# Performance work log

Hardware: AMD Instinct MI355X
Metric: run time of the kernel (lower is better)

## Reference

```python
import math
import jax
import jax.numpy as jnp
from jax import lax
import numpy as np

D_MODEL = 2048
BATCH = 4
SEQ = 4096
DEPTH = 2

GRID_W = 64
CTX_LEN = 256

DN_ALPHA = (2 * DEPTH) ** 0.25
DN_BETA = (8 * DEPTH) ** -0.25
N_SUB = 3
N_MOD = 3 * N_SUB
FFN_HALF = 0.5
D_FF = 5632
LN_EPS = 1e-5
RMS_EPS = 1e-6

BRANCH_W = D_MODEL // 2
N_BRANCH = 3

ATT_DH = 64
ATT_DV = 2 * ATT_DH
ATT_HEADS = BRANCH_W // ATT_DV
ATT_QK_W = ATT_HEADS * 2 * ATT_DH
ATT_BLOCK = 128
ROPE_BASE = 10000.0
ROPE_FREQS = ATT_DH // 4
LAMBDA_INIT_BASE = 0.8
LAMBDA_INIT_SPAN = 0.6
LAMBDA_INIT_RATE = 0.3

SSD_P = 64
SSD_HEADS = BRANCH_W // SSD_P
SSD_GROUPS = 4
SSD_HPG = SSD_HEADS // SSD_GROUPS
SSD_N = 128
SSD_CONV = 5
SSD_CHUNK = 128
SSD_INNER = SSD_HEADS * SSD_P
SSD_BC_W = SSD_GROUPS * SSD_N
SSD_XBC_W = SSD_INNER + 2 * SSD_BC_W
SSD_NORM_GROUP = SSD_INNER // SSD_GROUPS

S5_CH = BRANCH_W
S5_GROUP_CH = 16
S5_GROUPS = S5_CH // S5_GROUP_CH
S5_N = 64

IN_SPLITS = (ATT_QK_W, ATT_QK_W, ATT_HEADS * ATT_DV, SSD_INNER, SSD_XBC_W,
             2 * SSD_HEADS, S5_CH, N_BRANCH * D_MODEL)
IN_COLS = sum(IN_SPLITS)


def split_cols(t, sizes):
    cuts = [int(v) for v in np.cumsum(sizes)[:-1]]
    return jnp.split(t, cuts, axis=-1)


def flip_time(t, direction):
    return jnp.flip(t, axis=1) if direction else t


def layer_norm(t, g, b):
    tf = t.astype(jnp.float32)
    mu = jnp.mean(tf, axis=-1, keepdims=True)
    var = jnp.mean(jnp.square(tf - mu), axis=-1, keepdims=True)
    return ((tf - mu) * lax.rsqrt(var + LN_EPS) * g + b).astype(t.dtype)


def rms_norm(t, w):
    tf = t.astype(jnp.float32)
    return (tf * lax.rsqrt(jnp.mean(jnp.square(tf), axis=-1, keepdims=True) + RMS_EPS) * w).astype(t.dtype)


def swiglu(h, w1, w3, w2):
    return (jax.nn.silu(h @ w1) * (h @ w3)) @ w2


def adaln(m, j):
    return m[..., 3 * j, :], m[..., 3 * j + 1, :], m[..., 3 * j + 2, :]


def modulate(t, shift, scale):
    return t * (1.0 + scale) + shift


def post_norm(t, update, g, b):
    return layer_norm(DN_ALPHA * t + update, g, b)


def half_ffn(t, m, j, w1, w3, w2, g, b):
    shift, scale, gate = adaln(m, j)
    return post_norm(t, FFN_HALF * gate * swiglu(modulate(t, shift, scale), w1, w3, w2), g, b)


def axial_rope_tables(seq_len):
    rows = seq_len // GRID_W
    row = jnp.repeat(jnp.arange(rows), GRID_W)
    col = jnp.tile(jnp.arange(GRID_W), rows)
    inv = ROPE_BASE ** (-jnp.arange(ROPE_FREQS, dtype=jnp.float32) / ROPE_FREQS)
    ang = jnp.stack([row[:, None] * inv, col[:, None] * inv], axis=1)
    return jnp.cos(ang), jnp.sin(ang)


def apply_axial_rope(t, cos, sin):
    tr = t.astype(jnp.float32).reshape(*t.shape[:-1], 2, 2, ROPE_FREQS)
    t1, t2 = tr[..., 0, :], tr[..., 1, :]
    cs, sn = cos[:, None, None], sin[:, None, None]
    out = jnp.stack([t1 * cs - t2 * sn, t2 * cs + t1 * sn], axis=-2)
    return out.reshape(t.shape).astype(t.dtype)


def diff_attention(q, k, v, qc, kc, vc, lam_vec, subln_w, lam_init):
    bsz, seq = q.shape[:2]
    cos, sin = axial_rope_tables(seq)
    q = apply_axial_rope(q, cos, sin)
    k = apply_axial_rope(k, cos, sin)
    lv = lam_vec.astype(jnp.float32)
    lam = jnp.exp(jnp.sum(lv[0] * lv[1])) - jnp.exp(jnp.sum(lv[2] * lv[3])) + lam_init
    k_all = jnp.concatenate([kc, k], axis=1)
    v_all = jnp.concatenate([vc, v], axis=1)

    def attend(qb, kk, vv):
        s = jnp.einsum('bqhjd,bkhjd->bhjqk', qb, kk, preferred_element_type=jnp.float32) * (ATT_DH ** -0.5)
        p = jax.nn.softmax(s, axis=-1)
        a = p[:, :, 0] - lam * p[:, :, 1]
        return jnp.einsum('bhqk,bkhe->bqhe', a.astype(vv.dtype), vv)

    n_blk = seq // ATT_BLOCK
    q_blocks = q.reshape(bsz, n_blk, ATT_BLOCK, ATT_HEADS, 2, ATT_DH).swapaxes(0, 1)
    o = lax.map(lambda qb: attend(qb, k_all, v_all), q_blocks)
    o = o.swapaxes(0, 1).reshape(bsz, seq, ATT_HEADS, ATT_DV)
    oc = attend(qc, kc, vc)

    def heads_out(t):
        return (rms_norm(t, subln_w) * (1.0 - lam_init)).reshape(*t.shape[:2], ATT_HEADS * ATT_DV)

    return heads_out(o), heads_out(oc)


def dwconv_centred(u, w, b):
    out = lax.conv_general_dilated(
        u, w[:, None, :].astype(u.dtype), window_strides=(1,),
        padding=((SSD_CONV // 2, SSD_CONV // 2),),
        dimension_numbers=('NWC', 'WIO', 'NWC'), feature_group_count=u.shape[-1])
    return out + b.astype(u.dtype)


def ssd_chunked(xs, dt, a, bm, cm, h0):
    bsz, T, G, E, P = xs.shape
    N = bm.shape[-1]
    L = SSD_CHUNK
    nc = T // L
    f32 = jnp.float32
    xdt = (xs.astype(f32) * dt[..., None]).reshape(bsz, nc, L, G, E, P)
    bc = bm.astype(f32).reshape(bsz, nc, L, G, N)
    cc = cm.astype(f32).reshape(bsz, nc, L, G, N)
    da = (dt * a).reshape(bsz, nc, L, G, E).transpose(0, 1, 3, 4, 2)
    da_cs = jnp.cumsum(da, axis=-1)
    seg = da_cs[..., :, None] - da_cs[..., None, :]
    lower = jnp.tril(jnp.ones((L, L), dtype=bool))
    decay = jnp.where(lower, jnp.exp(jnp.where(lower, seg, 0.0)), 0.0)
    cb = jnp.einsum('bclgn,bcsgn->bcgls', cc, bc)
    y_diag = jnp.einsum('bcgels,bcsgep->bclgep', cb[:, :, :, None] * decay, xdt)
    to_end = jnp.exp(da_cs[..., -1:] - da_cs).transpose(0, 1, 4, 2, 3)
    states = jnp.einsum('bclgn,bclgep->bcgepn', bc, xdt * to_end[..., None])
    chunk_decay = jnp.exp(da_cs[..., -1])

    def carry_step(h, inp):
        dec, st = inp
        return h * dec[..., None, None] + st, h

    h_last, h_prev = lax.scan(carry_step, h0.astype(f32),
                              (chunk_decay.swapaxes(0, 1), states.swapaxes(0, 1)))
    h_prev = h_prev.swapaxes(0, 1)
    from_start = jnp.exp(da_cs).transpose(0, 1, 4, 2, 3)[..., None]
    y_off = jnp.einsum('bclgn,bcgepn->bclgep', cc, h_prev) * from_start
    return (y_diag + y_off).reshape(bsz, T, G, E, P), h_last


def mamba2_mixer(z, xbc, dt, zc, xbcc, dtc, conv_w, conv_b, a_log, dt_bias, d_skip, norm_w):
    f32 = jnp.float32
    a = -jnp.exp(a_log.astype(f32)).reshape(2, SSD_GROUPS, SSD_HPG)
    dsk = d_skip.astype(f32).reshape(SSD_GROUPS, SSD_HPG, 1)

    def prep(xbc_t, dt_t):
        bsz, T = xbc_t.shape[:2]
        xbc_t = jax.nn.silu(dwconv_centred(xbc_t, conv_w, conv_b))
        xs, bm, cm = split_cols(xbc_t, (SSD_INNER, SSD_BC_W, SSD_BC_W))
        xs = xs.reshape(bsz, T, SSD_GROUPS, SSD_HPG, SSD_P)
        bm = bm.reshape(bsz, T, SSD_GROUPS, SSD_N)
        cm = cm.reshape(bsz, T, SSD_GROUPS, SSD_N)
        dts = jax.nn.softplus(dt_t.astype(f32).reshape(bsz, T, 2, SSD_GROUPS, SSD_HPG)
                              + dt_bias.astype(f32).reshape(2, SSD_GROUPS, SSD_HPG))
        return xs, bm, cm, dts

    xs, bm, cm, dts = prep(xbc, dt)
    xsc, bmc, cmc, dtsc = prep(xbcc, dtc)
    y = xs.astype(f32) * dsk
    yc = xsc.astype(f32) * dsk
    h0 = jnp.zeros((xs.shape[0], SSD_GROUPS, SSD_HPG, SSD_P, SSD_N), f32)
    for direction in range(2):
        fl = lambda t: flip_time(t, direction)
        y_c, h_c = ssd_chunked(fl(xsc), fl(dtsc[:, :, direction]), a[direction], fl(bmc), fl(cmc), h0)
        y_l, _ = ssd_chunked(fl(xs), fl(dts[:, :, direction]), a[direction], fl(bm), fl(cm), h_c)
        yc = yc + fl(y_c)
        y = y + fl(y_l)

    def gate_norm(y_t, z_t):
        bsz, T = z_t.shape[:2]
        gated = y_t.reshape(bsz, T, SSD_INNER) * jax.nn.silu(z_t.astype(f32))
        normed = rms_norm(gated.reshape(bsz, T, SSD_GROUPS, SSD_NORM_GROUP),
                          norm_w.reshape(SSD_GROUPS, SSD_NORM_GROUP))
        return normed.reshape(bsz, T, SSD_INNER).astype(z_t.dtype)

    return gate_norm(y, z), gate_norm(yc, zc)


def complex_affine_combine(e1, e2):
    a1r, a1i, b1r, b1i = e1
    a2r, a2i, b2r, b2i = e2
    return (a1r * a2r - a1i * a2i, a1r * a2i + a1i * a2r,
            a2r * b1r - a2i * b1i + b2r, a2r * b1i + a2i * b1r + b2i)


def s5_scan(u, lam_re, lam_im, log_step, b_re, b_im, c_re, c_im, h0_re, h0_im):
    T = u.shape[1]
    step = jnp.exp(log_step)[:, None]
    mag = jnp.exp(lam_re * step)
    ang = lam_im * step
    ab_re, ab_im = mag * jnp.cos(ang), mag * jnp.sin(ang)
    den = lam_re * lam_re + lam_im * lam_im
    k_re = ((ab_re - 1.0) * lam_re + ab_im * lam_im) / den
    k_im = (ab_im * lam_re - (ab_re - 1.0) * lam_im) / den
    bb_re = k_re[..., None] * b_re - k_im[..., None] * b_im
    bb_im = k_re[..., None] * b_im + k_im[..., None] * b_re
    bu_re = jnp.einsum('btgh,gnh->btgn', u, bb_re)
    bu_im = jnp.einsum('btgh,gnh->btgn', u, bb_im)
    a_re = jnp.broadcast_to(ab_re, (1, T) + ab_re.shape)
    a_im = jnp.broadcast_to(ab_im, (1, T) + ab_im.shape)
    p_re, p_im, h_re, h_im = lax.associative_scan(
        complex_affine_combine, (a_re, a_im, bu_re, bu_im), axis=1)
    h_re, h_im = (h_re + p_re * h0_re[:, None] - p_im * h0_im[:, None],
                  h_im + p_re * h0_im[:, None] + p_im * h0_re[:, None])
    y = jnp.einsum('btgn,ghn->btgh', h_re, c_re) - jnp.einsum('btgn,ghn->btgh', h_im, c_im)
    return y, h_re[:, -1], h_im[:, -1]

# ... rest of the reference not shown
```

## Files before the change

### kernel.hip

```cpp
#include <hip/hip_runtime.h>
#include <hip/hip_bf16.h>
#include <cstdio>
#include <cstdint>
#include <cmath>

#ifndef MK_PER_PHASE
#define MK_PER_PHASE 0
#endif

#define LAS __attribute__((address_space(3)))
#define GAS __attribute__((address_space(1)))
typedef unsigned short bf16_t;
typedef short bf16x8 __attribute__((ext_vector_type(8)));
typedef float f32x4 __attribute__((ext_vector_type(4)));
typedef float f32x2 __attribute__((ext_vector_type(2)));
typedef float f32x16 __attribute__((ext_vector_type(16)));
typedef unsigned u32x4 __attribute__((ext_vector_type(4)));
typedef unsigned u32x2 __attribute__((ext_vector_type(2)));
typedef short s16x4 __attribute__((ext_vector_type(4)));

constexpr int NB = 4, SEQ = 4096, CTX = 256, RB = SEQ + CTX  , R = NB * RB  , NPAN = R / 256  , PPB = RB / 256  ;
constexpr int D = 2048, DFF = 5632, N13 = 2 * DFF, NMOD = 9 * D  ;
constexpr int LDP = 13312;
constexpr int NIN = 13568;
// ... 5 lines not shown
constexpr size_t MiB = 1u << 20;
constexpr size_t WS_CTL = 0, CTL_ZERO_BYTES = 1 * MiB;
constexpr size_t WS_MOD = 1 * MiB;
constexpr size_t WS_ROPE = 2 * MiB;
constexpr size_t WS_STATS = 2 * MiB + 65536;
constexpr size_t WS_IDENT = 2 * MiB + 262144;
constexpr size_t WS_MODP = 3 * MiB;
constexpr size_t WS_DT = 15 * MiB;
constexpr size_t WS_H = 18 * MiB;
constexpr size_t WS_HC = WS_H + 68 * MiB;
constexpr size_t WS_HM = 154 * MiB;
constexpr size_t WS_PROJ = 222 * MiB;
constexpr size_t WS_O = 664 * MiB;
constexpr size_t WS_YD = 732 * MiB;
constexpr size_t WS_YS = 800 * MiB;
constexpr size_t WS_W = 868 * MiB;
constexpr size_t W_13 = 0, W_2 = 88 * MiB, W_IN = 132 * MiB, W_B = 185 * MiB, W_O = 197 * MiB, W_GLU = 205 * MiB;
constexpr size_t WS_S5ST = 1075 * MiB;
constexpr size_t WS_S5H = 1143 * MiB;
constexpr size_t WS_S5M = 1183 * MiB;
constexpr size_t WS_S5A = 1207 * MiB;
constexpr size_t WS_GQ0 = WS_O + 34 * MiB, WS_GQ1 = WS_S5ST + 34 * MiB  , WS_GQ2 = 1208 * MiB;
constexpr size_t WS_END = 1242 * MiB;
__device__ __forceinline__ size_t gq_off(int j) { return j == 0 ? WS_GQ0 : (j == 1 ? WS_GQ1 : WS_GQ2); }
constexpr int S5M = 1088;
constexpr int CW_BAR = 4096;

__device__ __forceinline__ unsigned cvt_pk_bf16(float lo, float hi) { unsigned r; asm volatile("v_cvt_pk_bf16_f32 %0, %1, %2" : "=v"(r) : "v"(lo), "v"(hi)); return r; }
__device__ __forceinline__ float bflo(unsigned u) { return __uint_as_float(u << 16); }
__device__ __forceinline__ float bfhi(unsigned u) { return __uint_as_float(u & 0xffff0000u); }
__device__ __forceinline__ float bf1(bf16_t h) { return __uint_as_float((unsigned)h << 16); }
typedef _Float16 h16x2 __attribute__((ext_vector_type(2)));
typedef _Float16 h16x4 __attribute__((ext_vector_type(4)));
__device__ __forceinline__ f32x4 ld_h4(const _Float16* p) { const h16x4 h = *(const h16x4*)p; return (f32x4){(float)h[0], (float)h[1], (float)h[2], (float)h[3]}; }
__device__ __forceinline__ void st_h4(_Float16* p, f32x4 v) { h16x4 h; h[0] = (_Float16)v[0]; h[1] = (_Float16)v[1]; h[2] = (_Float16)v[2]; h[3] = (_Float16)v[3]; *(h16x4*)p = h; }
__device__ __forceinline__ float sigmoidf_(float x) { return __builtin_amdgcn_rcpf(1.0f + __builtin_amdgcn_exp2f(-1.4426950408889634f * x)); }
__device__ __forceinline__ float siluf_(float x) { return x * sigmoidf_(x); }
__device__ __forceinline__ int lane_now() { int l; asm volatile("v_mbcnt_lo_u32_b32 %0, -1, 0\n\tv_mbcnt_hi_u32_b32 %0, -1, %0" : "=v"(l)); return l; }
__device__ __forceinline__ float shx(float v, int m, int lane) { return __int_as_float(__builtin_amdgcn_ds_bpermute((lane ^ m) << 2, __float_as_int(v))); }
__device__ __forceinline__ float wave_sum(float v, int lane) {
#pragma unroll
    for (int o = 1; o < 64; o <<= 1) v += shx(v, o, lane);
    return v;
}
#define LDS_WAIT() asm volatile("s_waitcnt lgkmcnt(0)" ::: "memory")
#define VM_WAIT() asm volatile("s_waitcnt vmcnt(0)" ::: "memory")

namespace pg8 {
constexpr int BM = 256, BK = 64, HALF = 128, HTB = HALF * BK * 2, STAGE_BYTES = 8 * HTB, NXCD = 8, WGM = 8, PPB_ = 17;
__host__ __device__ __forceinline__ int lds_byte(int r, int c) { const int st = (r >> 4) * 2 + (c >> 5), rr = r & 15, cc = c & 31, ob = rr * 64 + cc * 2; return st * 1024 + (ob ^ (((ob >> 9) & 1) << 5)); }
__host__ __device__ __forceinline__ int perm32(int rho) { const int n = rho >> 4, i = rho & 15; return 8 * (i >> 2) + 4 * n + (i & 3); }
__host__ __device__ __forceinline__ void stage_rc(int b, int& R_, int& C_) { const int st = b / 1024, sb = b % 1024, swz = sb ^ (((sb >> 9) & 1) << 5); R_ = (st >> 1) * 16 + swz / 64; C_ = (st & 1) * 32 + (swz % 64) / 2; }

struct Unit { int pm, pn, aux, kt; const char* a; const char* b; };
struct Gemm { int lda, ldb, K; };

__device__ __forceinline__ void xcd_remap(int L, int nM, int nN, int& pm, int& pn) {
    const int nwg = nM * nN; int wgid = L;
    { const int q = nwg / NXCD, r = nwg % NXCD, xcd = wgid % NXCD, off = wgid / NXCD; wgid = (xcd < r ? xcd * (q + 1) : r * (q + 1) + (xcd - r) * q) + off; }
    const int nig = WGM * nN, gid = wgid / nig, fm = gid * WGM, gsz = (nM - fm) < WGM ? (nM - fm) : WGM;
    pm = fm + ((wgid % nig) % gsz); pn = (wgid % nig) / gsz;
}
struct StaticOrder {
    int nM, nN, nwg, G, c, kt, latonly, nctx; const char* A; const char* B; size_t tA, tB;
    __device__ __forceinline__ void init(int nM_, int nN_, int G_, int c_, const void* A_, int lda, const void* B_, int ldb, int K, int latonly_ = 0, int nctx_ = 0) { nM = nM_; nN = nN_; nwg = nM * nN; G = G_; c = c_; kt = K / BK; latonly = latonly_; nctx = nctx_;
        A = (const char*)A_; B = (const char*)B_; tA = (size_t)BM * lda * 2; tB = (size_t)BM * ldb * 2; }
// ... 644 lines not shown
            transpose_item64(w, w + 32, 1024, false, (bf16_t*)(W + W_GLU) + (size_t)(64 * nb) * 1024 + 64 * kb, 1024, scr, F.lane); }
    }
}
__device__ __forceinline__ void mod_partials(const Args& A_, Frame& F) {
    float* MODw = (float*)(F.ws + WS_MOD);
    LAS float* sl = (LAS float*)(F.lds + RING_OFF + 98304 + F.wave * 4096);
    const int nskip = (F.G > 64) ? 64 : 0; if ((int)blockIdx.x < nskip) return;
    for (int it = ((int)blockIdx.x - nskip) * NWAVES + F.wave; it < 2 * 72 * 16; it += (F.G - nskip) * NWAVES) {
        const int l = it / (72 * 16), r = it % (72 * 16), ks = r / 72, cg = r % 72;
        const int col = cg * 256 + F.lane * 4; const float* w = INP(I_WMOD) + ((size_t)l * D + ks * 128) * NMOD + col;
        const float* c = INP(I_C) + ks * 128; const float* cc = INP(I_CCTX) + ks * 128;
#pragma unroll
        for (int h = 0; h < 2; ++h) { const int k = F.lane + 64 * h;
            sl[0 * 128 + k] = siluf_(c[k]); sl[1 * 128 + k] = siluf_(c[D + k]); sl[2 * 128 + k] = siluf_(c[2 * D + k]); sl[3 * 128 + k] = siluf_(c[3 * D + k]); sl[4 * 128 + k] = siluf_(cc[k]); }
        LDS_WAIT(); asm volatile("" ::: "memory");
        f32x4 a0 = {0.f, 0.f, 0.f, 0.f}, a1 = a0, a2 = a0, a3 = a0, a4 = a0;
        for (int k0 = 0; k0 < 128; k0 += 16) {
            f32x4 wv[16];
#pragma unroll
            for (int e = 0; e < 16; ++e) wv[e] = *(const f32x4*)(w + (size_t)(k0 + e) * NMOD);
            asm volatile("s_waitcnt vmcnt(0)" ::: "memory");
#pragma unroll
            for (int e = 0; e < 16; ++e) { a0 += wv[e] * sl[0 * 128 + k0 + e]; a1 += wv[e] * sl[1 * 128 + k0 + e]; a2 += wv[e] * sl[2 * 128 + k0 + e]; a3 += wv[e] * sl[3 * 128 + k0 + e]; a4 += wv[e] * sl[4 * 128 + k0 + e]; }
        }
        const int r9 = col / D; const float sc = (r9 == 2 || r9 == 8) ? 0.5f : 1.0f;
        if (ks == 0) { const f32x4 bv = *(const f32x4*)(INP(I_BMOD) + (size_t)l * NMOD + col); a0 += bv; a1 += bv; a2 += bv; a3 += bv; a4 += bv; }
        float* o = MODw + (size_t)l * 5 * NMOD + col;
#pragma unroll
        for (int e = 0; e < 4; ++e) { unsafeAtomicAdd(o + e, a0[e] * sc); unsafeAtomicAdd(o + NMOD + e, a1[e] * sc); unsafeAtomicAdd(o + 2 * NMOD + e, a2[e] * sc); unsafeAtomicAdd(o + 3 * NMOD + e, a3[e] * sc); unsafeAtomicAdd(o + 4 * NMOD + e, a4[e] * sc); }
        LDS_WAIT(); asm volatile("" ::: "memory");
    }
}
__device__ __forceinline__ void ln_pass(Frame& F, bool do_ln, const float* lng, const float* lnb, const float* modnext  , float* out, const float* xin = nullptr, const float* cin = nullptr, int nslab = 0) {
    _Float16* H = (_Float16*)(F.ws + WS_H); const float* SL = (const float*)(F.ws + WS_YD); float* HC = (float*)(F.ws + WS_HC); bf16_t* HM = (bf16_t*)(F.ws + WS_HM); float* ST = (float*)(F.ws + WS_STATS);
    f32x4 G[8], Bv[8];
    if (do_ln) {
#pragma unroll
        for (int i = 0; i < 8; ++i) { G[i] = *(const f32x4*)(lng + 256 * i + 4 * F.lane); Bv[i] = *(const f32x4*)(lnb + 256 * i + 4 * F.lane); }
    }
    for (int row = F.gw; row < R; row += F.NGW) {
        const int b = row / RB, rr = row % RB; const bool isctx = rr < CTX; const int mi = isctx ? 4 : b;
        float* hc = HC + ((size_t)b * CTX + rr) * D; _Float16* hr = H + (size_t)row * D;
        f32x4 v[8], sh4[8], sc4[8]; float s = 0.f;
        if (xin) { const float* src = isctx ? cin + ((size_t)b * CTX + rr) * D : xin + ((size_t)b * SEQ + (rr - CTX)) * D;
#pragma unroll
            for (int i = 0; i < 8; ++i) v[i] = *(const f32x4*)(src + 256 * i + 4 * F.lane);
        } else if (isctx) {
#pragma unroll
            for (int i = 0; i < 8; ++i) v[i] = *(const f32x4*)(hc + 256 * i + 4 * F.lane);
            if (nslab) {
#pragma unroll 1
                for (int q = 0; q < 4; ++q) { f32x4 sv[8];
#pragma unroll
                    for (int i = 0; i < 8; ++i) sv[i] = *(const f32x4*)(SL + ((size_t)q * (NB * CTX) + (size_t)b * CTX + rr) * D + 256 * i + 4 * F.lane);
#pragma unroll
                    for (int i = 0; i < 8; ++i) v[i] = v[i] + sv[i]; } }
        } else {
#pragma unroll
            for (int i = 0; i < 8; ++i) v[i] = ld_h4(hr + 256 * i + 4 * F.lane);
        }
        if (modnext) { const float* sh = modnext + (size_t)mi * NMOD; const float* sc = sh + D;
#pragma unroll
            for (int i = 0; i < 8; ++i) { sh4[i] = *(const f32x4*)(sh + 256 * i + 4 * F.lane); sc4[i] = *(const f32x4*)(sc + 256 * i + 4 * F.lane); } }
        asm volatile("s_waitcnt vmcnt(0)" ::: "memory");
#pragma unroll
        for (int i = 0; i < 8; ++i) s += (v[i][0] + v[i][1]) + (v[i][2] + v[i][3]);
        if (do_ln) {
            const float mean = wave_sum(s, F.lane) * (1.f / D); float s2 = 0.f;
#pragma unroll
            for (int i = 0; i < 8; ++i) { v[i] = v[i] - mean; s2 += (v[i][0] * v[i][0] + v[i][1] * v[i][1]) + (v[i][2] * v[i][2] + v[i][3] * v[i][3]); }
            const float rstd = 1.0f / sqrtf(wave_sum(s2, F.lane) * (1.f / D) + LN_EPS);
            if (!isctx && F.lane == 0) *(f32x2*)(ST + (size_t)row * 2) = (f32x2){mean, rstd};
#pragma unroll
            for (int i = 0; i < 8; ++i) { v[i] = v[i] * rstd * G[i] + Bv[i]; if (isctx) *(f32x4*)(hc + 256 * i + 4 * F.lane) = v[i] * DN_ALPHA; }
        } else if (isctx) {
#pragma unroll
            for (int i = 0; i < 8; ++i) *(f32x4*)(hc + 256 * i + 4 * F.lane) = v[i] * DN_ALPHA;
        } else {
#pragma unroll
            for (int i = 0; i < 8; ++i) st_h4(hr + 256 * i + 4 * F.lane, v[i]);
            if (F.lane == 0) *(f32x2*)(ST + (size_t)row * 2) = (f32x2){0.f, 1.f};
        }
        if (modnext) {
#pragma unroll
            for (int i = 0; i < 8; ++i) { const f32x4 m = v[i] * (sc4[i] + 1.0f) + sh4[i];
                u32x2 w; w.x = cvt_pk_bf16(m[0], m[1]); w.y = cvt_pk_bf16(m[2], m[3]); *(u32x2*)(HM + (size_t)row * D + 256 * i + 4 * F.lane) = w; }
        }
        if (out && !isctx) { float* orow = out + ((size_t)b * SEQ + (rr - CTX)) * D;
#pragma unroll
            for (int i = 0; i < 8; ++i) *(f32x4*)(orow + 256 * i + 4 * F.lane) = v[i]; }
    }
}

__device__ __forceinline__ void dt_tile(Frame& F, int l, int tile) {
    const bf16_t* A = (const bf16_t*)(F.ws + WS_HM) + (size_t)tile * 32 * D; const bf16_t* Bt = (const bf16_t*)(F.ws + WS_W + W_IN) + (size_t)13312 * D; float* DT = (float*)(F.ws + WS_DT);
    const int r = F.lane & 31, h = F.lane >> 5;
    f32x16 acc;
#pragma unroll
    for (int i = 0; i < 16; ++i) acc[i] = 0.f;
    const bf16_t* ap = A + (size_t)r * D + 8 * h; const bf16_t* bp = Bt + (size_t)r * D + 8 * h;
    for (int k0 = 0; k0 < 128; k0 += 16) {
        bf16x8 af[16], bfv[16];
#pragma unroll
        for (int e = 0; e < 16; ++e) { af[e] = *(const bf16x8*)(ap + 16 * (k0 + e)); bfv[e] = *(const bf16x8*)(bp + 16 * (k0 + e)); }
#pragma unroll
        for (int e = 0; e < 16; ++e) acc = __builtin_amdgcn_mfma_f32_32x32x16_bf16(af[e], bfv[e], acc, 0, 0, 0);
    }
    const float bias = INP(I_DTB)[l * 32 + r];
#pragma unroll
    for (int rg = 0; rg < 16; ++rg) { const int row = tile * 32 + (rg & 3) + 8 * (rg >> 2) + 4 * h; const float x = acc[rg] + bias; DT[(size_t)row * 32 + r] = fmaxf(x, 0.f) + log1pf(expf(-fabsf(x))); }
}
__device__ __forceinline__ void ssd_conv_pass(const Args& A_, Frame& F, int l) {
    const bf16_t* P = (const bf16_t*)(F.ws + WS_PROJ); bf16_t* XC = (bf16_t*)(F.ws + WS_HM);
    const float* cw = INP(I_CONVW) + (size_t)l * 5 * 2048; const float* cb = INP(I_CONVB) + (size_t)l * 2048;
    for (int it = F.gw; it < (R / 8) * 4; it += F.NGW) {
        const int r0 = (it >> 2) * 8, c0 = (it & 3) * 512 + F.lane * 8; const int rr0 = r0 % RB; const int lo = (rr0 < CTX) ? 0 : CTX, hi = (rr0 < CTX) ? CTX : RB;
        u32x4 x[12];
#pragma unroll
        for (int h = 0; h < 12; ++h) { const int r2 = rr0 + h - 2; x[h] = (r2 >= lo && r2 < hi) ? *(const u32x4*)(P + (size_t)(r0 + h - 2) * LDP + PX + c0) : (u32x4){0u, 0u, 0u, 0u}; }
        f32x4 w0[5], w1[5];
#pragma unroll
        for (int k = 0; k < 5; ++k) { w0[k] = *(const f32x4*)(cw + k * 2048 + c0); w1[k] = *(const f32x4*)(cw + k * 2048 + c0 + 4); }
        const f32x4 b0 = *(const f32x4*)(cb + c0), b1 = *(const f32x4*)(cb + c0 + 4);
#pragma unroll
        for (int jr = 0; jr < 8; ++jr) { f32x4 a0 = b0, a1 = b1;
// ... 96 lines not shown
                  if (!skip) acc = __builtin_amdgcn_mfma_f32_32x32x16_bf16(af[ks], bfv[ks], acc, 0, 0, 0); } }
            bf16_t* yo = YD + (size_t)(r0 + 32 * lt + 4 * h) * 1024 + hd * 64 + ph * 32 + r;
#pragma unroll
            for (int rg = 0; rg < 16; ++rg) yo[(size_t)((rg & 3) + 8 * (rg >> 2)) * 1024] = bf16_1(acc[rg]);
        } else { const int nt = w - 4; const float eend = misc[0];
#pragma unroll
            for (int i = 0; i < 16; ++i) hacc[i] *= eend;
            { typedef short v4i16_t_ __attribute__((ext_vector_type(4)));
#pragma unroll
              for (int kh = 0; kh < 2; ++kh) {
              u32x4 xa[8]; f32x4 e0[8], e1[8]; s16x4 t0[8], t1[8];
#pragma unroll
              for (int ks = 4 * kh; ks < 4 * kh + 4; ++ks) { const int k0 = 16 * ks + 8 * h; xa[ks] = *(const LAS u32x4*)(XdT + r * LS + k0); e0[ks] = *(const LAS f32x4*)(ewL + k0); e1[ks] = *(const LAS f32x4*)(ewL + k0 + 4);
                  const LAS bf16_t* tb = Bs + (k0 + ((lane & 15) >> 2)) * LS + 32 * nt + 16 * ((lane >> 4) & 1) + 4 * (lane & 3);
                  t0[ks] = __builtin_bit_cast(s16x4, __builtin_amdgcn_ds_read_tr16_b64_v4i16((LAS v4i16_t_*)tb)); t1[ks] = __builtin_bit_cast(s16x4, __builtin_amdgcn_ds_read_tr16_b64_v4i16((LAS v4i16_t_*)(tb + 4 * LS))); }
#pragma unroll
              for (int ks = 4 * kh; ks < 4 * kh + 4; ++ks) { u32x4 aw;
                  aw.x = cvt_pk_bf16(bflo(xa[ks].x) * e0[ks][0], bfhi(xa[ks].x) * e0[ks][1]); aw.y = cvt_pk_bf16(bflo(xa[ks].y) * e0[ks][2], bfhi(xa[ks].y) * e0[ks][3]); aw.z = cvt_pk_bf16(bflo(xa[ks].z) * e1[ks][0], bfhi(xa[ks].z) * e1[ks][1]); aw.w = cvt_pk_bf16(bflo(xa[ks].w) * e1[ks][2], bfhi(xa[ks].w) * e1[ks][3]);
                  const bf16x8 bw = (bf16x8){t0[ks][0], t0[ks][1], t0[ks][2], t0[ks][3], t1[ks][0], t1[ks][1], t1[ks][2], t1[ks][3]};
                  hacc = __builtin_amdgcn_mfma_f32_32x32x16_bf16(__builtin_bit_cast(bf16x8, aw), bw, hacc, 0, 0, 0); } } }
        }
        __syncthreads();
        if (w >= 4) { const int nt = w - 4;
#pragma unroll
            for (int rg = 0; rg < 16; ++rg) Hb[((rg & 3) + 8 * (rg >> 2) + 4 * h) * LS + 32 * nt + r] = bf16_1(hacc[rg]); }
    }
    __syncthreads();
#undef SSD_R0
#undef SSD_ISSUE
#undef SSD_YFLUSH
}
__device__ __forceinline__ void s5_setup(const Args& A_, Frame& F, int l, int boff = 0) {
    LAS float* Pre = (LAS float*)(F.lds); LAS float* Pim = Pre + 2 * 17 * 64; LAS float* BBr = Pim + 2 * 17 * 64; LAS float* BBi = BBr + 2 * 64 * 16; LAS float* Kt = BBi + 2 * 64 * 16;
    LAS float* CrL = Kt + 8192; LAS float* CiL = CrL + 2048;
    bf16_t* Bt1 = (bf16_t*)(F.ws + WS_S5M); bf16_t* Bt2 = Bt1 + (size_t)64 * 512 * 256; float* A16 = (float*)(F.ws + WS_S5A);
    const int tid = F.tid;
    for (int g = (int)blockIdx.x - boff; g >= 0 && g < 64; g += F.G) {
        { f32x4 c4[2];
#pragma unroll
          for (int h = 0; h < 2; ++h) { const int e4 = tid * 4 & 1023, d = (tid >> 8); const int pg_ = (l * 2 + d) * 64 + g; c4[h] = *(const f32x4*)((h ? INP(I_CIM) : INP(I_CRE)) + (size_t)pg_ * 1024 + e4); }
          *(LAS f32x4*)(CrL + tid * 4) = c4[0]; *(LAS f32x4*)(CiL + tid * 4) = c4[1]; }
        if (tid < 128) { const int d = tid >> 6, n = tid & 63; const int pg_ = (l * 2 + d) * 64 + g;
            const float lre = INP(I_LRE)[pg_ * 64 + n], lim = INP(I_LIM)[pg_ * 64 + n], step = expf(INP(I_LSTEP)[pg_]);
            for (int dl = 0; dl <= 16; ++dl) { const float mag = expf(lre * step * (float)dl), ang = lim * step * (float)dl; Pre[(d * 17 + dl) * 64 + n] = mag * cosf(ang); Pim[(d * 17 + dl) * 64 + n] = mag * sinf(ang); }
            const float abr = Pre[(d * 17 + 1) * 64 + n], abi = Pim[(d * 17 + 1) * 64 + n];
            const float den = lre * lre + lim * lim; const float kre = ((abr - 1.f) * lre + abi * lim) / den, kim = (abi * lre - (abr - 1.f) * lim) / den;
            const float* br = INP(I_BRE) + ((size_t)pg_ * 64 + n) * 16; const float* bi = INP(I_BIM) + ((size_t)pg_ * 64 + n) * 16;
            f32x4 bq[4], bz[4];
#pragma unroll
            for (int q = 0; q < 4; ++q) { bq[q] = *(const f32x4*)(br + 4 * q); bz[q] = *(const f32x4*)(bi + 4 * q); }
#pragma unroll
            for (int i = 0; i < 16; ++i) { const float x = bq[i >> 2][i & 3], y = bz[i >> 2][i & 3]; BBr[(d * 64 + n) * 16 + i] = kre * x - kim * y; BBi[(d * 64 + n) * 16 + i] = kre * y + kim * x; }
            A16[((d * 64 + g) * 64 + n) * 2] = Pre[(d * 17 + 16) * 64 + n]; A16[((d * 64 + g) * 64 + n) * 2 + 1] = Pim[(d * 17 + 16) * 64 + n]; }
        __syncthreads();
        for (int q = 0; q < 16; ++q) { const int idx = tid + 512 * q; const int d = idx >> 12, dl = (idx >> 8) & 15, o = (idx >> 4) & 15, i = idx & 15;
            const LAS float* cr = CrL + (d * 16 + o) * 64; const LAS float* ci = CiL + (d * 16 + o) * 64; float acc = 0.f;
            for (int n = 0; n < 64; ++n) { const float pr = Pre[(d * 17 + dl) * 64 + n], pi = Pim[(d * 17 + dl) * 64 + n], br = BBr[(d * 64 + n) * 16 + i], bi = BBi[(d * 64 + n) * 16 + i];
                acc += cr[n] * (pr * br - pi * bi) - ci[n] * (pr * bi + pi * br); }
            Kt[idx] = acc; }
        __syncthreads();
        const float dsk = INP(I_S5D)[l * 1024 + 16 * g + (tid & 15)];
        for (int q = 0; q < 16; ++q) { const int item = tid + 512 * q; const int c1 = item >> 5, kb = (item & 31) * 8; const int rin = kb >> 4, i0 = kb & 15, rout = c1 >> 4, o = c1 & 15;
            const float dsko = __int_as_float(__builtin_amdgcn_ds_bpermute((((F.lane & ~15) | o)) << 2, __float_as_int(dsk)));
            float v[8];
#pragma unroll
            for (int e = 0; e < 8; ++e) { const int i = i0 + e; float x = 0.f; if (rout >= rin) x += Kt[((0 * 16 + (rout - rin)) * 16 + o) * 16 + i]; if (rin >= rout) x += Kt[((1 * 16 + (rin - rout)) * 16 + o) * 16 + i];
                if (rin == rout && i == o) x += dsko; v[e] = x; }
            u32x4 w; w.x = cvt_pk_bf16(v[0], v[1]); w.y = cvt_pk_bf16(v[2], v[3]); w.z = cvt_pk_bf16(v[4], v[5]); w.w = cvt_pk_bf16(v[6], v[7]);
            *(u32x4*)(Bt1 + ((size_t)g * 512 + c1) * 256 + kb) = w; }
        for (int q = 0; q < 16; ++q) { const int item = tid + 512 * q; const int c1 = item >> 5, kb = (item & 31) * 8; const int rin = kb >> 4, i0 = kb & 15; const int d = c1 >> 7, part = c1 & 1, n = (c1 >> 1) & 63;
            const int ex = (d == 0) ? 15 - rin : rin; const float pr = Pre[(d * 17 + ex) * 64 + n], pi = Pim[(d * 17 + ex) * 64 + n];
            float v[8];
#pragma unroll
            for (int e = 0; e < 8; ++e) { const float br = BBr[(d * 64 + n) * 16 + i0 + e], bi = BBi[(d * 64 + n) * 16 + i0 + e]; v[e] = part ? (pr * bi + pi * br) : (pr * br - pi * bi); }
            u32x4 w; w.x = cvt_pk_bf16(v[0], v[1]); w.y = cvt_pk_bf16(v[2], v[3]); w.z = cvt_pk_bf16(v[4], v[5]); w.w = cvt_pk_bf16(v[6], v[7]);
            *(u32x4*)(Bt1 + ((size_t)g * 512 + 256 + c1) * 256 + kb) = w; }
        for (int q = 0; q < 16; ++q) { const int item = tid + 512 * q; const int c2 = item >> 5, kb = (item & 31) * 8; const int rout = c2 >> 4, o = c2 & 15; const int d = kb >> 7, part = (kb >> 6) & 1, n0 = kb & 63;
            const int ex = (d == 0) ? rout + 1 : 16 - rout; const LAS float* cr = CrL + (d * 16 + o) * 64 + n0; const LAS float* ci = CiL + (d * 16 + o) * 64 + n0;
            float v[8];
#pragma unroll
            for (int e = 0; e < 8; ++e) { const float pr = Pre[(d * 17 + ex) * 64 + n0 + e], pi = Pim[(d * 17 + ex) * 64 + n0 + e]; v[e] = part ? -(cr[e] * pi + ci[e] * pr) : (cr[e] * pr - ci[e] * pi); }
            u32x4 w; w.x = cvt_pk_bf16(v[0], v[1]); w.y = cvt_pk_bf16(v[2], v[3]); w.z = cvt_pk_bf16(v[4], v[5]); w.w = cvt_pk_bf16(v[6], v[7]);
            *(u32x4*)(Bt2 + ((size_t)g * 256 + c2) * 256 + kb) = w; }
        __syncthreads();
    }
}
__device__ __forceinline__ void s5_carry(Frame& F, int cid) {
    const int b = cid >> 7, d = (cid >> 6) & 1, g = cid & 63, n = F.lane;
    const unsigned* ST = (const unsigned*)((const bf16_t*)(F.ws + WS_S5ST) + ((size_t)g * S5M + b * 272) * 256 + d * 128) + n;
    bf16_t* HP = (bf16_t*)(F.ws + WS_S5H) + ((size_t)g * 1280 + b * 272) * 256 + d * 128 + n;
    const float* A16 = (const float*)(F.ws + WS_S5A); const float ar = A16[((d * 64 + g) * 64 + n) * 2], ai = A16[((d * 64 + g) * 64 + n) * 2 + 1];
    float hr = 0.f, hi_ = 0.f;
// ... 38 lines not shown


__global__ void __launch_bounds__(NWAVES * 64, 2) trunk_fwd(Args args) {
    extern __shared__ __attribute__((aligned(16))) unsigned char lds_raw[];
    Frame F;
    F.lds = (LAS unsigned char*)lds_raw;
    F.tid = threadIdx.x; F.lane = F.tid & 63; F.wave = __builtin_amdgcn_readfirstlane(F.tid >> 6);
    F.G = gridDim.x; { const int bx = blockIdx.x; F.vcu = (F.G % 8 == 0) ? (bx % 8) * (F.G / 8) + bx / 8 : bx; }
    F.gw = F.vcu * NWAVES + F.wave; F.NGW = F.G * NWAVES;
    F.ws = args.ws;
    volatile LAS unsigned* MISC = (volatile LAS unsigned*)(F.lds + MISC_OFF);
    for (int u = F.tid; u < (LDS_BYTES - LDSCTL_OFF) / 4; u += NWAVES * 64) ((LAS unsigned*)(F.lds + LDSCTL_OFF))[u] = 0u;
    __syncthreads();
    if (threadIdx.x < 32) ((LAS unsigned long long*)(F.lds + INTAB_OFF))[threadIdx.x] = (unsigned long long)args.in[threadIdx.x];
    __syncthreads();
    (void)xcd_barrier_post((unsigned*)(args.ws + WS_CTL) + CW_BAR, MISC + 8);
    const int lo = args.ph_lo, hi = args.ph_hi;
    const int wave0 = __builtin_amdgcn_readfirstlane((int)threadIdx.x >> 6);
    int pid = 0;
#define PH_BEGIN if (pid >= lo && pid < hi) { GAS unsigned char* wsg_ = (GAS unsigned char*)args.ws; int tid_; asm volatile("v_mbcnt_lo_u32_b32 %1, -1, 0\n\tv_mbcnt_hi_u32_b32 %1, -1, %1 ; PHASE_MARK_BEGIN %2" : "+s"(wsg_), "=v"(tid_) : "i"(__LINE__) : "memory"); tid_ += wave0 * 64; unsigned char* ws = (unsigned char*)wsg_; F.ws = ws; F.tid = tid_; F.lane = tid_ & 63; F.wave = __builtin_amdgcn_readfirstlane(tid_ >> 6); F.gw = F.vcu * NWAVES + F.wave;
#define PH_END   asm volatile("; PHASE_MARK_END %0" :: "i"(__LINE__)); if (pid + 1 < hi) { XcdBarrier bar_; bar_.bar = (unsigned*)(args.ws + WS_CTL) + CW_BAR; bar_.x = xb_xcc_id(); bar_.st = (volatile LAS unsigned*)(F.lds + MISC_OFF) + 8; xcd_barrier(bar_, wave0 * 64 + lane_now()); } } ++pid;

#define MOD ((float*)(ws + WS_MOD))
#define Hbuf ((float*)(ws + WS_H))
#define HM ((bf16_t*)(ws + WS_HM))
#define PROJ ((bf16_t*)(ws + WS_PROJ))
#define ROPEC ((float*)(ws + WS_ROPE))
#define ROPES (ROPEC + 1024)
#define WGT (ws + WS_W)

    PH_BEGIN
        s5_setup(args, F, 0);
        mod_partials(args, F);
        if (F.gw == 1) { float* idn = (float*)(ws + WS_IDENT); for (int i = F.lane; i < 2048; i += 64) { idn[i] = 1.0f; idn[2048 + i] = 0.0f; } }
        if (F.gw == 0) {
#pragma unroll
            for (int i = 0; i < 16; ++i) { const int idx = i * 64 + F.lane, pos = idx >> 4, f = idx & 15; const float inv = powf(10000.0f, -(float)f / 16.0f); const float ang = (float)pos * inv; ROPEC[idx] = cosf(ang); ROPES[idx] = sinf(ang); } }
    PH_END
    PH_BEGIN
        convert_layer_weights(args, F, 0);
        ln_pass(F, false, nullptr, nullptr, MOD, nullptr, INP(I_X), INP(I_CTX));
    PH_END

    for (int s = 0; s < 6; ++s) {
        const int l = s / 3, j = s - 3 * l;
        if (j != 1) {
            const int f = j >> 1;
            PH_BEGIN
                const int lat = (l == 1 && j == 2); pg8::Gemm g{D, D, D}; pg8::StaticOrder S; S.init(lat ? 64 : NPAN, N13 / 256, F.G, (int)blockIdx.x, HM, D, (const bf16_t*)(WGT + W_13) + (size_t)f * N13 * D, D, D, lat);
                EpiSwiGLU E{PROJ};
                pg8::gemm_phase<EpiSwiGLU, pg8::StaticOrder>(F.lds + RING_OFF, g, S, E, F.tid);
            PH_END
        } else {
            PH_BEGIN
                pg8::Gemm g{D, D, D}; pg8::StaticOrder S; S.init(NPAN, LDP / 256, F.G, (int)blockIdx.x, HM, D, (const bf16_t*)(WGT + W_IN), D, D);
                EpiProj E{PROJ, (float*)(ws + WS_DT), ROPEC, ROPES, (bf16_t*)(ws + WS_O)};
                pg8::gemm_phase<EpiProj, pg8::StaticOrder>(F.lds + RING_OFF, g, S, E, F.tid);
                { const int nfull = (NPAN * (LDP / 256)) % F.G;
                  if ((int)blockIdx.x >= nfull) { const int nw = (F.G - nfull) * NWAVES; for (int t = ((int)blockIdx.x - nfull) * NWAVES + F.wave; t < R / 32; t += nw) dt_tile(F, l, t); } }
            PH_END
            PH_BEGIN
                ssd_conv_pass(args, F, l);
                asm volatile("" : "+v"(F.tid));
                { pg8::Gemm g{256, 256, 256}; S5AOrder S{F.G, (int)blockIdx.x, (const char*)(ws + WS_O), (const char*)(ws + WS_S5M)};
                  EpiS5A E{(unsigned char*)(ws + WS_YS), (bf16_t*)(ws + WS_S5ST)};
                  pg8::gemm_phase<EpiS5A, S5AOrder>(F.lds + RING_OFF, g, S, E, F.tid); }
            PH_END
            PH_BEGIN
                if (F.wave < 2) s5_carry(F, (int)blockIdx.x * 2 + F.wave);
                ssd_chain_fast(args, F, l, (int)blockIdx.x);
// ... 80 lines not shown
```

Measured before the change: 9.135 ms.

## Widen ln_pass accesses, cache modulation rows, parallelize S5 setup and init

ln_pass switches to 16-byte fp16 and bf16 accesses through a new per-lane column mapping. It also assigns rows so each wave stays within one batch, which lets it load the shift/scale modulation vectors once instead of every row. s5_setup spreads the transition-power table across all threads, transposes the C matrices into LDS, and computes the Kt kernel with vectorized accumulators per thread. The identity and RoPE table init moves from two single waves to a whole block. The new row mapping assumes the wave count divides evenly by the batch and sequence size, so a different wave count could leave rows uncovered.

```diff
diff --git a/kernel.hip b/kernel.hip
--- a/kernel.hip
+++ b/kernel.hip
@@ -61,6 +61,7 @@
 __device__ __forceinline__ float bf1(bf16_t h) { return __uint_as_float((unsigned)h << 16); }
 typedef _Float16 h16x2 __attribute__((ext_vector_type(2)));
 typedef _Float16 h16x4 __attribute__((ext_vector_type(4)));
+typedef _Float16 h16x8 __attribute__((ext_vector_type(8)));
 __device__ __forceinline__ f32x4 ld_h4(const _Float16* p) { const h16x4 h = *(const h16x4*)p; return (f32x4){(float)h[0], (float)h[1], (float)h[2], (float)h[3]}; }
 __device__ __forceinline__ void st_h4(_Float16* p, f32x4 v) { h16x4 h; h[0] = (_Float16)v[0]; h[1] = (_Float16)v[1]; h[2] = (_Float16)v[2]; h[3] = (_Float16)v[3]; *(h16x4*)p = h; }
 __device__ __forceinline__ float sigmoidf_(float x) { return __builtin_amdgcn_rcpf(1.0f + __builtin_amdgcn_exp2f(-1.4426950408889634f * x)); }
@@ -771,36 +772,40 @@
     }
 }
 __device__ __forceinline__ void ln_pass(Frame& F, bool do_ln, const float* lng, const float* lnb, const float* modnext  , float* out, const float* xin = nullptr, const float* cin = nullptr, int nslab = 0) {
+#define LNCO(i) (512 * ((i) >> 1) + 8 * F.lane + 4 * ((i) & 1))
     _Float16* H = (_Float16*)(F.ws + WS_H); const float* SL = (const float*)(F.ws + WS_YD); float* HC = (float*)(F.ws + WS_HC); bf16_t* HM = (bf16_t*)(F.ws + WS_HM); float* ST = (float*)(F.ws + WS_STATS);
     f32x4 G[8], Bv[8];
     if (do_ln) {
 #pragma unroll
-        for (int i = 0; i < 8; ++i) { G[i] = *(const f32x4*)(lng + 256 * i + 4 * F.lane); Bv[i] = *(const f32x4*)(lnb + 256 * i + 4 * F.lane); }
-    }
-    for (int row = F.gw; row < R; row += F.NGW) {
-        const int b = row / RB, rr = row % RB; const bool isctx = rr < CTX; const int mi = isctx ? 4 : b;
+        for (int i = 0; i < 8; ++i) { G[i] = *(const f32x4*)(lng + LNCO(i)); Bv[i] = *(const f32x4*)(lnb + LNCO(i)); }
+    }
+    const int nper = F.NGW / NB; f32x4 sh4[8], sc4[8];
+    for (int it = 0; it < SEQ / nper + 1; ++it) {
+        int b = F.gw / nper, rr = CTX + (F.gw % nper) + nper * it;
+        if (it == SEQ / nper) { if (F.gw >= NB * CTX) break; b = F.gw / CTX; rr = F.gw % CTX; }
+        const int row = b * RB + rr; const bool isctx = rr < CTX; const int mi = isctx ? 4 : b;
         float* hc = HC + ((size_t)b * CTX + rr) * D; _Float16* hr = H + (size_t)row * D;
-        f32x4 v[8], sh4[8], sc4[8]; float s = 0.f;
+        f32x4 v[8]; float s = 0.f;
         if (xin) { const float* src = isctx ? cin + ((size_t)b * CTX + rr) * D : xin + ((size_t)b * SEQ + (rr - CTX)) * D;
 #pragma unroll
-            for (int i = 0; i < 8; ++i) v[i] = *(const f32x4*)(src + 256 * i + 4 * F.lane);
+            for (int i = 0; i < 8; ++i) v[i] = *(const f32x4*)(src + LNCO(i));
         } else if (isctx) {
 #pragma unroll
-            for (int i = 0; i < 8; ++i) v[i] = *(const f32x4*)(hc + 256 * i + 4 * F.lane);
+            for (int i = 0; i < 8; ++i) v[i] = *(const f32x4*)(hc + LNCO(i));
             if (nslab) {
 #pragma unroll 1
                 for (int q = 0; q < 4; ++q) { f32x4 sv[8];
 #pragma unroll
-                    for (int i = 0; i < 8; ++i) sv[i] = *(const f32x4*)(SL + ((size_t)q * (NB * CTX) + (size_t)b * CTX + rr) * D + 256 * i + 4 * F.lane);
+                    for (int i = 0; i < 8; ++i) sv[i] = *(const f32x4*)(SL + ((size_t)q * (NB * CTX) + (size_t)b * CTX + rr) * D + LNCO(i));
 #pragma unroll
                     for (int i = 0; i < 8; ++i) v[i] = v[i] + sv[i]; } }
         } else {
 #pragma unroll
-            for (int i = 0; i < 8; ++i) v[i] = ld_h4(hr + 256 * i + 4 * F.lane);
+            for (int k = 0; k < 4; ++k) { const h16x8 h = *(const h16x8*)(hr + LNCO(2 * k)); v[2 * k] = (f32x4){(float)h[0], (float)h[1], (float)h[2], (float)h[3]}; v[2 * k + 1] = (f32x4){(float)h[4], (float)h[5], (float)h[6], (float)h[7]}; }
         }
-        if (modnext) { const float* sh = modnext + (size_t)mi * NMOD; const float* sc = sh + D;
-#pragma unroll
-            for (int i = 0; i < 8; ++i) { sh4[i] = *(const f32x4*)(sh + 256 * i + 4 * F.lane); sc4[i] = *(const f32x4*)(sc + 256 * i + 4 * F.lane); } }
+        if (modnext && (it == 0 || it == SEQ / nper)) { const float* sh = modnext + (size_t)mi * NMOD; const float* sc = sh + D;
+#pragma unroll
+            for (int i = 0; i < 8; ++i) { sh4[i] = *(const f32x4*)(sh + LNCO(i)); sc4[i] = *(const f32x4*)(sc + LNCO(i)); } }
         asm volatile("s_waitcnt vmcnt(0)" ::: "memory");
 #pragma unroll
         for (int i = 0; i < 8; ++i) s += (v[i][0] + v[i][1]) + (v[i][2] + v[i][3]);
@@ -811,25 +816,29 @@
             const float rstd = 1.0f / sqrtf(wave_sum(s2, F.lane) * (1.f / D) + LN_EPS);
             if (!isctx && F.lane == 0) *(f32x2*)(ST + (size_t)row * 2) = (f32x2){mean, rstd};
 #pragma unroll
-            for (int i = 0; i < 8; ++i) { v[i] = v[i] * rstd * G[i] + Bv[i]; if (isctx) *(f32x4*)(hc + 256 * i + 4 * F.lane) = v[i] * DN_ALPHA; }
+            for (int i = 0; i < 8; ++i) { v[i] = v[i] * rstd * G[i] + Bv[i]; if (isctx) *(f32x4*)(hc + LNCO(i)) = v[i] * DN_ALPHA; }
         } else if (isctx) {
 #pragma unroll
-            for (int i = 0; i < 8; ++i) *(f32x4*)(hc + 256 * i + 4 * F.lane) = v[i] * DN_ALPHA;
+            for (int i = 0; i < 8; ++i) *(f32x4*)(hc + LNCO(i)) = v[i] * DN_ALPHA;
         } else {
 #pragma unroll
-            for (int i = 0; i < 8; ++i) st_h4(hr + 256 * i + 4 * F.lane, v[i]);
+            for (int k = 0; k < 4; ++k) { h16x8 h;
+#pragma unroll
+                for (int e = 0; e < 4; ++e) { h[e] = (_Float16)v[2 * k][e]; h[4 + e] = (_Float16)v[2 * k + 1][e]; }
+                *(h16x8*)(hr + LNCO(2 * k)) = h; }
             if (F.lane == 0) *(f32x2*)(ST + (size_t)row * 2) = (f32x2){0.f, 1.f};
         }
         if (modnext) {
 #pragma unroll
-            for (int i = 0; i < 8; ++i) { const f32x4 m = v[i] * (sc4[i] + 1.0f) + sh4[i];
-                u32x2 w; w.x = cvt_pk_bf16(m[0], m[1]); w.y = cvt_pk_bf16(m[2], m[3]); *(u32x2*)(HM + (size_t)row * D + 256 * i + 4 * F.lane) = w; }
+            for (int k = 0; k < 4; ++k) { const f32x4 m0 = v[2 * k] * (sc4[2 * k] + 1.0f) + sh4[2 * k], m1 = v[2 * k + 1] * (sc4[2 * k + 1] + 1.0f) + sh4[2 * k + 1];
+                u32x4 w; w.x = cvt_pk_bf16(m0[0], m0[1]); w.y = cvt_pk_bf16(m0[2], m0[3]); w.z = cvt_pk_bf16(m1[0], m1[1]); w.w = cvt_pk_bf16(m1[2], m1[3]); *(u32x4*)(HM + (size_t)row * D + LNCO(2 * k)) = w; }
         }
         if (out && !isctx) { float* orow = out + ((size_t)b * SEQ + (rr - CTX)) * D;
 #pragma unroll
-            for (int i = 0; i < 8; ++i) *(f32x4*)(orow + 256 * i + 4 * F.lane) = v[i]; }
-    }
-}
+            for (int i = 0; i < 8; ++i) *(f32x4*)(orow + LNCO(i)) = v[i]; }
+    }
+}
+#undef LNCO
 
 __device__ __forceinline__ void dt_tile(Frame& F, int l, int tile) {
     const bf16_t* A = (const bf16_t*)(F.ws + WS_HM) + (size_t)tile * 32 * D; const bf16_t* Bt = (const bf16_t*)(F.ws + WS_W + W_IN) + (size_t)13312 * D; float* DT = (float*)(F.ws + WS_DT);
@@ -992,17 +1001,23 @@
 }
 __device__ __forceinline__ void s5_setup(const Args& A_, Frame& F, int l, int boff = 0) {
     LAS float* Pre = (LAS float*)(F.lds); LAS float* Pim = Pre + 2 * 17 * 64; LAS float* BBr = Pim + 2 * 17 * 64; LAS float* BBi = BBr + 2 * 64 * 16; LAS float* Kt = BBi + 2 * 64 * 16;
-    LAS float* CrL = Kt + 8192; LAS float* CiL = CrL + 2048;
+    LAS float* CrL = Kt + 8192; LAS float* CiL = CrL + 2048; LAS float* CrT = CiL + 2048; LAS float* CiT = CrT + 2048;
     bf16_t* Bt1 = (bf16_t*)(F.ws + WS_S5M); bf16_t* Bt2 = Bt1 + (size_t)64 * 512 * 256; float* A16 = (float*)(F.ws + WS_S5A);
     const int tid = F.tid;
     for (int g = (int)blockIdx.x - boff; g >= 0 && g < 64; g += F.G) {
         { f32x4 c4[2];
 #pragma unroll
           for (int h = 0; h < 2; ++h) { const int e4 = tid * 4 & 1023, d = (tid >> 8); const int pg_ = (l * 2 + d) * 64 + g; c4[h] = *(const f32x4*)((h ? INP(I_CIM) : INP(I_CRE)) + (size_t)pg_ * 1024 + e4); }
-          *(LAS f32x4*)(CrL + tid * 4) = c4[0]; *(LAS f32x4*)(CiL + tid * 4) = c4[1]; }
+          *(LAS f32x4*)(CrL + tid * 4) = c4[0]; *(LAS f32x4*)(CiL + tid * 4) = c4[1];
+          const int d = tid >> 8, o = (tid & 255) >> 4, n4 = (tid & 15) * 4;
+#pragma unroll
+          for (int e = 0; e < 4; ++e) { CrT[(d * 64 + n4 + e) * 16 + o] = c4[0][e]; CiT[(d * 64 + n4 + e) * 16 + o] = c4[1][e]; } }
+        for (int q = tid; q < 2 * 17 * 64; q += 512) { const int d = q / (17 * 64), dl = (q >> 6) % 17, n = q & 63; const int pg_ = (l * 2 + d) * 64 + g;
+            const float lre = INP(I_LRE)[pg_ * 64 + n], lim = INP(I_LIM)[pg_ * 64 + n], step = expf(INP(I_LSTEP)[pg_]);
+            const float mag = expf(lre * step * (float)dl), ang = lim * step * (float)dl; Pre[q] = mag * cosf(ang); Pim[q] = mag * sinf(ang); }
+        __syncthreads();
         if (tid < 128) { const int d = tid >> 6, n = tid & 63; const int pg_ = (l * 2 + d) * 64 + g;
-            const float lre = INP(I_LRE)[pg_ * 64 + n], lim = INP(I_LIM)[pg_ * 64 + n], step = expf(INP(I_LSTEP)[pg_]);
-            for (int dl = 0; dl <= 16; ++dl) { const float mag = expf(lre * step * (float)dl), ang = lim * step * (float)dl; Pre[(d * 17 + dl) * 64 + n] = mag * cosf(ang); Pim[(d * 17 + dl) * 64 + n] = mag * sinf(ang); }
+            const float lre = INP(I_LRE)[pg_ * 64 + n], lim = INP(I_LIM)[pg_ * 64 + n];
             const float abr = Pre[(d * 17 + 1) * 64 + n], abi = Pim[(d * 17 + 1) * 64 + n];
             const float den = lre * lre + lim * lim; const float kre = ((abr - 1.f) * lre + abi * lim) / den, kim = (abi * lre - (abr - 1.f) * lim) / den;
             const float* br = INP(I_BRE) + ((size_t)pg_ * 64 + n) * 16; const float* bi = INP(I_BIM) + ((size_t)pg_ * 64 + n) * 16;
@@ -1013,11 +1028,14 @@
             for (int i = 0; i < 16; ++i) { const float x = bq[i >> 2][i & 3], y = bz[i >> 2][i & 3]; BBr[(d * 64 + n) * 16 + i] = kre * x - kim * y; BBi[(d * 64 + n) * 16 + i] = kre * y + kim * x; }
             A16[((d * 64 + g) * 64 + n) * 2] = Pre[(d * 17 + 16) * 64 + n]; A16[((d * 64 + g) * 64 + n) * 2 + 1] = Pim[(d * 17 + 16) * 64 + n]; }
         __syncthreads();
-        for (int q = 0; q < 16; ++q) { const int idx = tid + 512 * q; const int d = idx >> 12, dl = (idx >> 8) & 15, o = (idx >> 4) & 15, i = idx & 15;
-            const LAS float* cr = CrL + (d * 16 + o) * 64; const LAS float* ci = CiL + (d * 16 + o) * 64; float acc = 0.f;
+        { const int d = tid >> 8, dl = (tid >> 4) & 15, i = tid & 15;
+            f32x4 acc[4] = {{0.f, 0.f, 0.f, 0.f}, {0.f, 0.f, 0.f, 0.f}, {0.f, 0.f, 0.f, 0.f}, {0.f, 0.f, 0.f, 0.f}};
             for (int n = 0; n < 64; ++n) { const float pr = Pre[(d * 17 + dl) * 64 + n], pi = Pim[(d * 17 + dl) * 64 + n], br = BBr[(d * 64 + n) * 16 + i], bi = BBi[(d * 64 + n) * 16 + i];
-                acc += cr[n] * (pr * br - pi * bi) - ci[n] * (pr * bi + pi * br); }
-            Kt[idx] = acc; }
+                const float tr = pr * br - pi * bi, ti = pr * bi + pi * br;
+#pragma unroll
+                for (int o4 = 0; o4 < 4; ++o4) { const f32x4 cr = *(const LAS f32x4*)(CrT + (d * 64 + n) * 16 + 4 * o4), ci = *(const LAS f32x4*)(CiT + (d * 64 + n) * 16 + 4 * o4); acc[o4] += cr * tr - ci * ti; } }
+#pragma unroll
+            for (int o = 0; o < 16; ++o) Kt[((d * 16 + dl) * 16 + o) * 16 + i] = acc[o >> 2][o & 3]; }
         __syncthreads();
         const float dsk = INP(I_S5D)[l * 1024 + 16 * g + (tid & 15)];
         for (int q = 0; q < 16; ++q) { const int item = tid + 512 * q; const int c1 = item >> 5, kb = (item & 31) * 8; const int rin = kb >> 4, i0 = kb & 15, rout = c1 >> 4, o = c1 & 15;
@@ -1122,10 +1140,10 @@
     PH_BEGIN
         s5_setup(args, F, 0);
         mod_partials(args, F);
-        if (F.gw == 1) { float* idn = (float*)(ws + WS_IDENT); for (int i = F.lane; i < 2048; i += 64) { idn[i] = 1.0f; idn[2048 + i] = 0.0f; } }
-        if (F.gw == 0) {
-#pragma unroll
-            for (int i = 0; i < 16; ++i) { const int idx = i * 64 + F.lane, pos = idx >> 4, f = idx & 15; const float inv = powf(10000.0f, -(float)f / 16.0f); const float ang = (float)pos * inv; ROPEC[idx] = cosf(ang); ROPES[idx] = sinf(ang); } }
+        if ((int)blockIdx.x == F.G - 1) {
+            { float* idn = (float*)(ws + WS_IDENT); for (int i = F.tid; i < 2048; i += NWAVES * 64) { idn[i] = 1.0f; idn[2048 + i] = 0.0f; } }
+#pragma unroll
+            for (int i2 = 0; i2 < 2; ++i2) { const int idx = (F.wave * 2 + i2) * 64 + F.lane, pos = idx >> 4, f = idx & 15; const float inv = powf(10000.0f, -(float)f / 16.0f); const float ang = (float)pos * inv; ROPEC[idx] = cosf(ang); ROPES[idx] = sinf(ang); } }
     PH_END
     PH_BEGIN
         convert_layer_weights(args, F, 0);
```

Result: no change. 9.065 ms (-0.8%).
